# Kernel optimization log

Measured on AMD Instinct MI355X. Metric: run time of the kernel, lower is better.

The kernel has to match this reference:

```python
import math
import jax
import jax.numpy as jnp
from jax import lax
import numpy as np

D_MODEL = 2048
BATCH = 1
SEQ = 8192
DEPTH = 4

N_MEM = 256
Q_BLOCK = 128
RMS_EPS = 1e-6
NEG_INF = -1e30
MAX_POS_OFFSET = 1024

S5_WIDTH = 1024
S5_GROUP = 16
S5_GROUPS = S5_WIDTH // S5_GROUP
S5_STATE = 64
S5_DT_MIN = 1e-3
S5_DT_MAX = 1e-1

FOX_HEADS = 8
FOX_HEAD_DIM = 128
FOX_WIDTH = FOX_HEADS * FOX_HEAD_DIM
FOX_FORGET_BIAS = 2.0

MEM_HEADS = 4
MEM_HEAD_DIM = 128
MEM_WIDTH = MEM_HEADS * MEM_HEAD_DIM

MLA_HEADS = 8
MLA_Q_RANK = 512
MLA_KV_RANK = 512
MLA_NOPE = 128
MLA_ROPE = 64
MLA_V = 128
MLA_WIDTH = MLA_HEADS * MLA_V
ROPE_THETA = 10000.0

NSA_HEADS = 8
NSA_KV_GROUPS = 2
NSA_HEAD_DIM = 128
NSA_WIDTH = NSA_HEADS * NSA_HEAD_DIM
NSA_KV = NSA_KV_GROUPS * NSA_HEAD_DIM
NSA_CMP_LEN = 32
NSA_CMP_STRIDE = 16
NSA_CMP_HIDDEN = 256
NSA_SLC_BLOCK = 64
NSA_SLC_TOPK = 16
NSA_WINDOW = 512
FORCE_SCORE = 1e6

T5_BUCKETS = 32
T5_MAX_DIST = 1024

N_EVEN = (DEPTH + 1) // 2
N_ODD = DEPTH // 2
EVEN_SPLITS = (S5_WIDTH, S5_WIDTH, FOX_WIDTH, FOX_WIDTH, FOX_WIDTH, FOX_HEADS, FOX_WIDTH, MEM_WIDTH, MEM_WIDTH)
ODD_SPLITS = (MLA_Q_RANK, MLA_KV_RANK, MLA_ROPE, MLA_WIDTH, NSA_WIDTH, NSA_KV, NSA_KV, NSA_KV, NSA_KV, NSA_KV, NSA_KV, 3 * NSA_HEADS, NSA_WIDTH, MEM_WIDTH, MEM_WIDTH)
EVEN_IN = sum(EVEN_SPLITS)
ODD_IN = sum(ODD_SPLITS)
MIX_WIDTH = S5_WIDTH + FOX_WIDTH + MEM_WIDTH


def rms_norm(x, g):
    xf = x.astype(jnp.float32)
    y = xf * lax.rsqrt(jnp.mean(xf * xf, axis=-1, keepdims=True) + RMS_EPS)
    return (y * g.astype(jnp.float32)).astype(x.dtype)


def split_cols(h, sizes):
    return jnp.split(h, np.cumsum(sizes)[:-1].tolist(), axis=-1)


def rope(x, positions):
    half = x.shape[-1] // 2
    inv_freq = ROPE_THETA ** (-jnp.arange(half, dtype=jnp.float32) / half)
    ang = positions.astype(jnp.float32)[..., None] * inv_freq
    cos = jnp.cos(ang)[:, :, None, :]
    sin = jnp.sin(ang)[:, :, None, :]
    x1 = x[..., :half].astype(jnp.float32)
    x2 = x[..., half:].astype(jnp.float32)
    return jnp.concatenate([x1 * cos - x2 * sin, x1 * sin + x2 * cos], axis=-1).astype(x.dtype)


def t5_bucket(dist):
    n = jnp.maximum(dist, 0)
    max_exact = T5_BUCKETS // 2
    log_ratio = jnp.log(jnp.maximum(n, 1).astype(jnp.float32) / max_exact) / math.log(T5_MAX_DIST / max_exact)
    large = jnp.minimum(max_exact + (log_ratio * (T5_BUCKETS - max_exact)).astype(jnp.int32), T5_BUCKETS - 1)
    return jnp.where(n < max_exact, n, large)


def causal_block_attention(q, k, v, scale, log_decay=None):
    B_, L, H, _ = q.shape
    nblk = L // Q_BLOCK
    k_idx = jnp.arange(L)
    qb = q.reshape(B_, nblk, Q_BLOCK, H, -1).swapaxes(0, 1)
    cb = None if log_decay is None else log_decay.reshape(B_, nblk, Q_BLOCK, H).swapaxes(0, 1)
    ck = None if log_decay is None else log_decay.transpose(0, 2, 1)[:, :, None, :]

    def one_block(args):
        qi, ci, blk = args
        s = jnp.einsum('bqhd,bkhd->bhqk', qi, k, preferred_element_type=jnp.float32) * scale
        if ci is not None:
            s = s + ci.transpose(0, 2, 1)[..., None] - ck
        t = blk * Q_BLOCK + jnp.arange(Q_BLOCK)
        s = jnp.where(k_idx[None, :] <= t[:, None], s, NEG_INF)
        p = jax.nn.softmax(s, axis=-1)
        return jnp.einsum('bhqk,bkhd->bqhd', p.astype(v.dtype), v)

    o = lax.map(one_block, (qb, cb, jnp.arange(nblk)))
    return o.swapaxes(0, 1).reshape(B_, L, H, v.shape[-1])


def memory_attention(q, mem_kv):
    B_, L, _ = q.shape
    M = mem_kv.shape[1]
    qh = q.reshape(B_, L, MEM_HEADS, MEM_HEAD_DIM)
    km, vm = jnp.split(mem_kv, 2, axis=-1)
    km = km.reshape(B_, M, MEM_HEADS, MEM_HEAD_DIM)
    vm = vm.reshape(B_, M, MEM_HEADS, MEM_HEAD_DIM)
    s = jnp.einsum('blhd,bmhd->bhlm', qh, km, preferred_element_type=jnp.float32) * MEM_HEAD_DIM ** -0.5
    p = jax.nn.softmax(s, axis=-1)
    return jnp.einsum('bhlm,bmhd->blhd', p.astype(vm.dtype), vm).reshape(B_, L, MEM_WIDTH)


def s5_mixer(u, lam_re, lam_im, log_dt, b_re, b_im, c_re, c_im, d_skip, w_glu):
    f32 = jnp.float32
    B_, L, _ = u.shape
    uf = u.astype(f32).reshape(B_, L, S5_GROUPS, S5_GROUP)
    dt = jnp.exp(log_dt.astype(f32))[:, None]
    lr = lam_re.astype(f32)
    li = lam_im.astype(f32)
    mag = jnp.exp(lr * dt)
    ab_re = mag * jnp.cos(li * dt)
    ab_im = mag * jnp.sin(li * dt)
    den = lr * lr + li * li
    nr = ab_re - 1.0
    f_re = (nr * lr + ab_im * li) / den
    f_im = (ab_im * lr - nr * li) / den
    br = b_re.astype(f32)
    bim = b_im.astype(f32)
    bb_re = f_re[..., None] * br - f_im[..., None] * bim
    bb_im = f_re[..., None] * bim + f_im[..., None] * br
    bu_re = jnp.einsum('gpc,blgc->blgp', bb_re, uf)
    bu_im = jnp.einsum('gpc,blgc->blgp', bb_im, uf)
    a_re = jnp.broadcast_to(ab_re, bu_re.shape)
    a_im = jnp.broadcast_to(ab_im, bu_im.shape)

    def combine(e1, e2):
        a1r, a1i, b1r, b1i = e1
        a2r, a2i, b2r, b2i = e2
        return (a2r * a1r - a2i * a1i, a2r * a1i + a2i * a1r,
                a2r * b1r - a2i * b1i + b2r, a2r * b1i + a2i * b1r + b2i)

    _, _, xr, xi = lax.associative_scan(combine, (a_re, a_im, bu_re, bu_im), axis=1)
    y = (jnp.einsum('gcp,blgp->blgc', c_re.astype(f32), xr)
         - jnp.einsum('gcp,blgp->blgc', c_im.astype(f32), xi)
         + d_skip.astype(f32) * uf).reshape(B_, L, S5_WIDTH)
    z = jax.nn.gelu(y)
    z = z * jax.nn.sigmoid(z @ w_glu.astype(f32))
    return z.astype(u.dtype)


def mla_attention(c_q, c_kv, k_rope, positions, g_cq, g_ckv, w_uq, w_ukv):
    B_, L, _ = c_q.shape
    q = (rms_norm(c_q, g_cq) @ w_uq).reshape(B_, L, MLA_HEADS, MLA_NOPE + MLA_ROPE)
    q = jnp.concatenate([q[..., :MLA_NOPE], rope(q[..., MLA_NOPE:], positions)], axis=-1)
    kv = (rms_norm(c_kv, g_ckv) @ w_ukv).reshape(B_, L, MLA_HEADS, MLA_NOPE + MLA_V)
    kr = rope(k_rope[:, :, None, :], positions)
    k = jnp.concatenate([kv[..., :MLA_NOPE], jnp.broadcast_to(kr, (B_, L, MLA_HEADS, MLA_ROPE))], axis=-1)
    v = kv[..., MLA_NOPE:]
    o = causal_block_attention(q, k, v, (MLA_NOPE + MLA_ROPE) ** -0.5)
    return o.reshape(B_, L, MLA_WIDTH)


def nsa_attention(q, k_cmp, v_cmp, k_slc, v_slc, k_win, v_win, gate_logits, positions, t5_table, cmp_pe, cmp_w1, cmp_w2):
    f32 = jnp.float32
    B_, L, _ = q.shape
    G = NSA_KV_GROUPS
    R = NSA_HEADS // NSA_KV_GROUPS
    dh = NSA_HEAD_DIM
    scale = dh ** -0.5
    nblk = L // Q_BLOCK
    qh = q.reshape(B_, L, G, R, dh)
    k_cmp, v_cmp, k_slc, v_slc, k_win, v_win = [t.reshape(B_, L, G, dh) for t in (k_cmp, v_cmp, k_slc, v_slc, k_win, v_win)]
    gates = jax.nn.sigmoid(gate_logits.astype(f32)).reshape(B_, L, G, R, 3)

    n_cmp = (L - NSA_CMP_LEN) // NSA_CMP_STRIDE + 1
    cmp_idx = np.arange(n_cmp)[:, None] * NSA_CMP_STRIDE + np.arange(NSA_CMP_LEN)[None, :]

    def compress(t, pe, w1, w2):
        blocks = t[:, cmp_idx] + pe[None, None, :, None, :]
        blocks = blocks.transpose(0, 1, 3, 2, 4).reshape(B_, n_cmp, G, NSA_CMP_LEN * dh)
        return jax.nn.gelu(blocks @ w1) @ w2

    kc = compress(k_cmp, cmp_pe[0], cmp_w1[0], cmp_w2[0])
    vc = compress(v_cmp, cmp_pe[1], cmp_w1[1], cmp_w2[1])
    cmp_end = cmp_idx[:, -1]
    cmp_end_j = jnp.asarray(cmp_end)
    pos_cmp = positions[:, cmp_end]

    n_slc = L // NSA_SLC_BLOCK
    n_top = min(NSA_SLC_TOPK, n_slc)
    cs = np.arange(n_cmp) * NSA_CMP_STRIDE
    ss = np.arange(n_slc) * NSA_SLC_BLOCK
    ov = np.clip(np.minimum(cs[:, None] + NSA_CMP_LEN, ss[None, :] + NSA_SLC_BLOCK) - np.maximum(cs[:, None], ss[None, :]), 0, None) / NSA_CMP_LEN
    overlap = jnp.asarray(ov, jnp.float32)
    k_slc_g = k_slc.transpose(0, 2, 1, 3)
    v_slc_g = v_slc.transpose(0, 2, 1, 3)

    k_win_p = jnp.pad(k_win, ((0, 0), (NSA_WINDOW, 0), (0, 0), (0, 0)))
    v_win_p = jnp.pad(v_win, ((0, 0), (NSA_WINDOW, 0), (0, 0), (0, 0)))
# ... rest of the reference not shown
```

## Files before the change

kernel.hip:

```cpp
#include <hip/hip_runtime.h>
#include <hip/hip_cooperative_groups.h>
#include <cstdio>
#include <cstdint>
namespace cg = cooperative_groups;

typedef unsigned short bf16;
typedef short bf16x8 __attribute__((ext_vector_type(8)));
typedef float f32x16 __attribute__((ext_vector_type(16)));
typedef float f32x4 __attribute__((ext_vector_type(4)));
typedef __bf16 bf2v __attribute__((ext_vector_type(2)));
typedef float f2v __attribute__((ext_vector_type(2)));

#define DI __device__ __forceinline__
#define MFMA32(a, b, c) __builtin_amdgcn_mfma_f32_32x32x16_bf16((a), (b), (c), 0, 0, 0)

#ifndef LB2
#define LB2 2
#endif
#ifndef REP_PH
#define REP_PH -1
#endif
#ifndef PHM
#define PHM 1023
#endif
// ... 470 lines not shown
template <int DK>
struct KVPre {
  uint4 k[DK / 32];
  uint4 v[4];
  float aux;
};
constexpr int AT_VS = 25600;
constexpr int AT_AUX = 43008;
constexpr int AT_X0 = 43264;
constexpr int AT_IMP = AT_X0 + 12800;
constexpr int AT_SEL = AT_IMP + 16896;

template <int DK, bool PV, class SF, class PH>
DI void attn_tile(const bf16x8 (&qf)[DK / 16], f32x16 (&o)[4], float& m, float& l, const char* smem, SF sf, PH ph) {
  const int lane = otid() & 63, r = lane & 31, h = lane >> 5;
  const bf16* Ks = (const bf16*)smem;
  const bf16* Vs = (const bf16*)(smem + AT_VS);
  const float* auxs = (const float*)(smem + AT_AUX);
  f32x16 s[2];
#pragma unroll
  for (int kb = 0; kb < 2; ++kb) {
#pragma unroll
    for (int i = 0; i < 16; ++i) s[kb][i] = 0.f;
#pragma unroll
    for (int ks = 0; ks < DK / 16; ++ks) {
      bf16x8 a = *(const bf16x8*)(Ks + (kb * 32 + r) * (DK + 8) + ks * 16 + h * 8);
      s[kb] = MFMA32(a, qf[ks], s[kb]);
    }
  }
  float mx = m;
#pragma unroll
  for (int kb = 0; kb < 2; ++kb)
#pragma unroll
    for (int i = 0; i < 16; ++i) {
      int kl = kb * 32 + crow(i, h);
      float v = sf(s[kb][i], kl, auxs[kl]);
      s[kb][i] = v;
      mx = fmaxf(mx, v);
    }
  mx = fmaxf(mx, __shfl_xor(mx, 32));
  float alpha = ex2(m - mx);
  m = mx;
  float psum = 0.f;
#pragma unroll
  for (int kb = 0; kb < 2; ++kb)
#pragma unroll
    for (int i = 0; i < 16; ++i) {
      float pv = ex2(s[kb][i] - mx);
      s[kb][i] = pv;
      psum += pv;
    }
  l = l * alpha + psum;
  ph(0, s[0]);
  ph(1, s[1]);
  if (PV) {
    if (__builtin_amdgcn_ballot_w64(alpha != 1.f) != 0ull) {
#pragma unroll
      for (int d = 0; d < 4; ++d)
#pragma unroll
        for (int i = 0; i < 16; ++i) o[d][i] *= alpha;
    }
#pragma unroll
    for (int st = 0; st < 4; ++st) {
      const int kb = st >> 1, s2 = st & 1;
      uint4 pu;
      pu.x = pack2(s[kb][8 * s2 + 0], s[kb][8 * s2 + 1]);
      pu.y = pack2(s[kb][8 * s2 + 2], s[kb][8 * s2 + 3]);
      pu.z = pack2(s[kb][8 * s2 + 4], s[kb][8 * s2 + 5]);
      pu.w = pack2(s[kb][8 * s2 + 6], s[kb][8 * s2 + 7]);
      bf16x8 pf = __builtin_bit_cast(bf16x8, pu);
#pragma unroll
      for (int d = 0; d < 4; ++d) {
        const bf16* vp = Vs + (d * 32 + r) * 68 + st * 16 + 4 * h;
        uint2 lo = *(const uint2*)vp;
        uint2 hi = *(const uint2*)(vp + 8);
        uint4 vu = make_uint4(lo.x, lo.y, hi.x, hi.y);
        bf16x8 vf = __builtin_bit_cast(bf16x8, vu);
        o[d] = MFMA32(vf, pf, o[d]);
      }
    }
  }
}

struct NoHook { DI void operator()(int, const f32x16&) const {} };

template <int DK, bool PV, bool PF, class Ctx>
DI void attn_run(const bf16x8 (&qf)[DK / 16], f32x16 (&o)[4], float& m, float& l, const bf16* K1, int ldk1,
                 const bf16* K2, int ldk2, const bf16* Vt, int ldv, int first, Ctx& ctx, char* smem) {
  const int tid = otid();
  int tcur = first;
  if (tcur < 0) return;
  constexpr int CPR = DK / 8;
  constexpr int NKC = DK / 32;
  uint4 rk0, rk1, rk2, rk3, rk4 = make_uint4(0, 0, 0, 0), rk5 = make_uint4(0, 0, 0, 0), rv[4];
  float raux;
  bf16* Ks = (bf16*)smem;
  bf16* Vs = (bf16*)(smem + AT_VS);
  auto ldk = [&](int i, int key0) -> uint4 {
    int c = otid() + 256 * i;
    int row = c / CPR, cc = c % CPR;
    const bf16* src;
    if (DK == 128 || cc < 16) src = K1 + (size_t)(key0 + row) * ldk1 + cc * 8;
    else src = K2 + (size_t)(key0 + row) * ldk2 + (cc - 16) * 8;
    return *(const uint4*)src;
  };
  auto stk = [&](int i, const uint4& v) {
    int c = tid + 256 * i;
    int row = c / CPR, cc = c % CPR;
    *(uint4*)(Ks + row * (DK + 8) + cc * 8) = v;
  };
  auto gload = [&](int key0) {
    rk0 = ldk(0, key0); rk1 = ldk(1, key0); rk2 = ldk(2, key0); rk3 = ldk(3, key0);
    if (NKC > 4) { rk4 = ldk(4, key0); rk5 = ldk(5, key0); }
    const int tl = otid();
#pragma unroll
    for (int i = 0; i < 4; ++i) {
      int c = tl + 256 * i;
      int d = c >> 3, cc = c & 7;
      rv[i] = *(const uint4*)(Vt + (size_t)d * ldv + key0 + cc * 8);
    }
    raux = (tid < 64) ? ctx.aux(key0 + tid) : 0.f;
  };
  auto sstore = [&]() {
    stk(0, rk0); stk(1, rk1); stk(2, rk2); stk(3, rk3);
    if (NKC > 4) { stk(4, rk4); stk(5, rk5); }
#pragma unroll
    for (int i = 0; i < 4; ++i) {
      int c = tid + 256 * i;
      int d = c >> 3, cc = c & 7;
      uint2* dst = (uint2*)(Vs + d * 68 + cc * 8);
      dst[0] = make_uint2(rv[i].x, rv[i].y);
      dst[1] = make_uint2(rv[i].z, rv[i].w);
    }
    if (tid < 64) ((float*)(smem + AT_AUX))[tid] = raux;
  };
  if (PF) gload(tcur * 64);
  while (tcur >= 0) {
    __syncthreads();
    if (!PF) gload(tcur * 64);
    sstore();
    __syncthreads();
    int tnext = ctx.next(tcur);
    if (PF && tnext >= 0) gload(tnext * 64);
    if (!ctx.skip(tcur)) {
      const int tc = tcur;
      if (Ctx::HAS_FAST && ctx.fast(tc)) {
        attn_tile<DK, PV>(qf, o, m, l, smem,
                          [&](float s, int kl, float ax) { return ctx.score_fast(s, tc * 64 + kl, ax, tc); },
                          [&](int kb, const f32x16& pt) { ctx.hook(kb, pt, tc); });
      } else {
        attn_tile<DK, PV>(qf, o, m, l, smem,
                          [&](float s, int kl, float ax) { return ctx.score(s, tc * 64 + kl, ax, tc); },
                          [&](int kb, const f32x16& pt) { ctx.hook(kb, pt, tc); });
      }
    }
    tcur = tnext;
  }
}

template <int DK>
DI void load_q(bf16x8 (&qf)[DK / 16], const bf16* qrow, int h) {
#pragma unroll
  for (int ks = 0; ks < DK / 16; ++ks) qf[ks] = *(const bf16x8*)(qrow + ks * 16 + h * 8);
}
DI void zero_o(f32x16 (&o)[4]) {
#pragma unroll
  for (int d = 0; d < 4; ++d)
#pragma unroll
    for (int i = 0; i < 16; ++i) o[d][i] = 0.f;
}

struct CtxCausal {
  int tq, q0w, last; float sc;
  DI int next(int t) const { return t + 1 <= last ? t + 1 : -1; }
  DI float aux(int) const { return 0.f; }
  DI bool skip(int t) const { return t * 64 > q0w + 31; }
  DI float score(float s, int key, float, int) const { return key <= tq ? s * sc : NEG; }
  static constexpr bool HAS_FAST = true;
  DI bool fast(int t) const { return t * 64 + 63 <= q0w; }
  DI float score_fast(float s, int, float, int) const { return s * sc; }
  DI void hook(int, const f32x16&, int) const {}
};
struct CtxFox {
  int tq, q0w, last; float sc, cq; const float* cuml; const float* cpre;
  DI int next(int t) const { return t + 1 <= last ? t + 1 : -1; }
  DI float aux(int key) const { return cuml[key] + cpre[key >> 7]; }
  DI bool skip(int t) const { return t * 64 > q0w + 31; }
  DI float score(float s, int key, float ax, int) const { return key <= tq ? s * sc + (cq - ax) * LOG2E : NEG; }
  static constexpr bool HAS_FAST = true;
  DI bool fast(int t) const { return t * 64 + 63 <= q0w; }
  DI float score_fast(float s, int, float ax, int) const { return s * sc + (cq - ax) * LOG2E; }
  DI void hook(int, const f32x16&, int) const {}
};
struct CtxMem {
  float sc;
  DI int next(int t) const { return t + 1 < 4 ? t + 1 : -1; }
  DI float aux(int) const { return 0.f; }
  DI bool skip(int) const { return false; }
  DI float score(float s, int, float, int) const { return s * sc; }
  static constexpr bool HAS_FAST = false;
  DI bool fast(int) const { return false; }
  DI float score_fast(float s, int, float, int) const { return s * sc; }
  DI void hook(int, const f32x16&, int) const {}
};

DI void store_out_A(const f32x16 (&o)[4], float inv_l, const bf16* grow, bf16* orow, int h) {
#pragma unroll
  for (int d = 0; d < 4; ++d)
#pragma unroll
    for (int i4 = 0; i4 < 4; ++i4) {
      int dv0 = d * 32 + 8 * i4 + 4 * h;
      uint2 gu = *(const uint2*)(grow + dv0);
      float g0 = bflo(gu.x), g1 = bfhi(gu.x), g2 = bflo(gu.y), g3 = bfhi(gu.y);
      uint2 ou;
      ou.x = pack2(o[d][4 * i4 + 0] * inv_l * silu(g0), o[d][4 * i4 + 1] * inv_l * silu(g1));
      ou.y = pack2(o[d][4 * i4 + 2] * inv_l * silu(g2), o[d][4 * i4 + 3] * inv_l * silu(g3));
      *(uint2*)(orow + dv0) = ou;
    }
}

        struct CtxCmp {
          int tq, posq, last; float sc; const float* lutr; const int* pos; float invl; float* imp; int ql; bool p2;
          DI int next(int t) const { return t + 1 <= last ? t + 1 : -1; }
          DI float aux(int key) const { int n = key < 511 ? key : 510; return __int_as_float(pos[16 * n + 31]); }
          DI bool skip(int) const { return false; }
          DI float score(float s, int key, float ax, int) const {
            bool valid = (16 * key + 31 <= tq) && key < 511;
            int d = posq - __float_as_int(ax);
            d = d < 0 ? 0 : (d > 799 ? 799 : d);
            return valid ? s * sc + lutr[d] : NEG;
          }
          static constexpr bool HAS_FAST = false;
          DI bool fast(int) const { return false; }
          DI float score_fast(float s, int key, float ax, int t) const { return score(s, key, ax, t); }
          DI void hook(int kb, const f32x16& pt, int tc) const {
            if (!p2) return;
            const int lane = otid() & 63, h = lane >> 5, r = lane & 31;
#pragma unroll
            for (int gq = 0; gq < 4; ++gq) {
              float p3 = 0.5f * pt[4 * gq + 3];
              float vm = (pt[4 * gq] + pt[4 * gq + 1] + pt[4 * gq + 2] + p3) * invl;
              float vs = p3 * invl;
              vm += __shfl_xor(vm, 8); vm += __shfl_xor(vm, 16);
              vs += __shfl_xor(vs, 8); vs += __shfl_xor(vs, 16);
              int j = tc * 16 + kb * 8 + 2 * gq + h;
              if (r < 8) { atomicAdd(&imp[ql * 132 + j], vm); atomicAdd(&imp[ql * 132 + j + 1], vs); }
            }
          }
        };
struct CtxSlc {
  int tq, posq; float sc; const float* lutr; const int* pos; unsigned long long ulo, uhi, mlo, mhi;
  const int* posmax; float bfar; int q0;
  static constexpr bool HAS_FAST = false;
  DI bool fast(int t) const {
    return (t * 64 + 63 < q0) && (__builtin_amdgcn_ballot_w64(posq - posmax[t] < 799) == 0ull);
  }
  DI float score_fast(float s, int, float, int t) const { return mine(t) ? s * sc + bfar : NEG; }
  DI bool inu(int j) const {
    unsigned long long a = (ulo >> (j & 63)) & (j < 64 ? 1ull : 0ull);
    unsigned long long b = (uhi >> (j & 63)) & (j >= 64 ? 1ull : 0ull);
    return (a | b) != 0ull;
  }
  DI bool mine(int j) const {
    unsigned long long a = (mlo >> (j & 63)) & (j < 64 ? 1ull : 0ull);
    unsigned long long b = (mhi >> (j & 63)) & (j >= 64 ? 1ull : 0ull);
    return (a | b) != 0ull;
  }
  DI int next(int t) const { for (int j = t + 1; j < 128; ++j) if (inu(j)) return j; return -1; }
  DI float aux(int key) const { return __int_as_float(pos[key]); }
  DI bool skip(int t) const { return __builtin_amdgcn_ballot_w64(mine(t)) == 0ull; }
  DI float score(float s, int key, float ax, int t) const {
    bool valid = mine(t) && key <= tq;
    int d = posq - __float_as_int(ax);
    d = d < 0 ? 0 : (d > 799 ? 799 : d);
    return valid ? s * sc + lutr[d] : NEG;
  }
  DI void hook(int, const f32x16&, int) const {}
};
struct CtxWin {
  int tq, posq, last; float sc; const float* lutr; const int* pos;
  DI int next(int t) const { return t + 1 <= last ? t + 1 : -1; }
  DI float aux(int key) const { return __int_as_float(pos[key]); }
  DI bool skip(int) const { return false; }
  DI float score(float s, int key, float ax, int) const {
    bool valid = key <= tq && (tq - key) < 512;
    int d = posq - __float_as_int(ax);
    d = d < 0 ? 0 : (d > 799 ? 799 : d);
    return valid ? s * sc + lutr[d] : NEG;
  }
  static constexpr bool HAS_FAST = false;
  DI bool fast(int) const { return false; }
  DI float score_fast(float s, int key, float ax, int t) const { return score(s, key, ax, t); }
  DI void hook(int, const f32x16&, int) const {}
};

#define XB_TMO      128
#define XB_XCNT(j)  (256  + 64 * (j))
#define XB_XSUB(j)  (1280 + 64 * (j))
#define XB_XGEN(j)  (2304 + 64 * (j))
#define XB_TOP      3328
#define XB_TOPGEN   3392
#define XCD_BAR_WORDS 3456
#define XB_SPIN_CAP (1u << 18)
#define LAS __attribute__((address_space(3)))

__device__ __forceinline__ unsigned xb_ld(unsigned* p)              { return __hip_atomic_load(p, __ATOMIC_RELAXED, __HIP_MEMORY_SCOPE_AGENT); }
__device__ __forceinline__ unsigned xb_add(unsigned* p, unsigned v) { return __hip_atomic_fetch_add(p, v, __ATOMIC_RELAXED, __HIP_MEMORY_SCOPE_AGENT); }
__device__ __forceinline__ unsigned xb_xcc_id() { return (unsigned)__builtin_amdgcn_s_getreg((3 << 11) | 20) & 0xFu; }
#define XB_SPIN(cond, bar) do { unsigned _sp = 0; while (cond) { __builtin_amdgcn_s_sleep(1); \
    if ((++_sp & 255u) == 0u) { if (xb_ld(&(bar)[XB_TMO])) break; if (_sp > XB_SPIN_CAP) { atomicAdd(&(bar)[XB_TMO], 1u); break; } } } } while (0)

struct XcdBarrier {
    unsigned* bar; unsigned x;
    volatile LAS unsigned* st;
};

__device__ __forceinline__ XcdBarrier xcd_barrier_post(unsigned* bar, volatile LAS unsigned* st) {
    XcdBarrier b; b.bar = bar; b.x = xb_xcc_id(); b.st = st;
    if (threadIdx.x == 0) (void)xb_add(&bar[XB_XCNT(b.x)], 1u);
    return b;
}
__device__ __forceinline__ void xcd_barrier_complete(unsigned* bar, unsigned x, unsigned& nloc, unsigned& nx) {
    const unsigned G = gridDim.x * gridDim.y * gridDim.z;
    unsigned sum, cnt, mine, sp = 0u;
    for (;;) {
        sum = 0u; cnt = 0u; mine = 0u;
#pragma unroll
        for (unsigned j = 0; j < 16; ++j) { const unsigned c = xb_ld(&bar[XB_XCNT(j)]); sum += c; cnt += (c > 0u) ? 1u : 0u; mine = (j == x) ? c : mine; }
        if (sum == G) break;
        __builtin_amdgcn_s_sleep(1);
        if ((++sp & 255u) == 0u) { if (xb_ld(&bar[XB_TMO])) break; if (sp > XB_SPIN_CAP) { atomicAdd(&bar[XB_TMO], 1u); break; } }
    }
    nloc = mine > 0u ? mine : 1u; nx = cnt > 0u ? cnt : 1u;
}

__device__ __forceinline__ void xcd_barrier(const XcdBarrier& b) {
    asm volatile("s_waitcnt vmcnt(0)" ::: "memory");
    __syncthreads();
    if (threadIdx.x == 0) {
        unsigned* bar = b.bar;
        __builtin_amdgcn_s_waitcnt(0);
        unsigned nloc = b.st[0], nx = b.st[1];
        if (nloc == 0u) { xcd_barrier_complete(bar, b.x, nloc, nx); b.st[0] = nloc; b.st[1] = nx; }
        const unsigned old = xb_add(&bar[XB_XSUB(b.x)], 1u);
        const unsigned gen = old / nloc;
        if (old + 1u == (gen + 1u) * nloc) {
            __builtin_amdgcn_fence(__ATOMIC_RELEASE, "agent");
            asm volatile("s_waitcnt vmcnt(0)" ::: "memory");
            const unsigned og = xb_add(&bar[XB_TOP], 1u);
            const unsigned tg = og / nx;
            if (og + 1u == (tg + 1u) * nx) xb_add(&bar[XB_TOPGEN], 1u);
            else XB_SPIN(xb_ld(&bar[XB_TOPGEN]) == tg, bar);
            __builtin_amdgcn_fence(__ATOMIC_ACQUIRE, "agent");
            xb_add(&bar[XB_XGEN(b.x)], 1u);
            asm volatile("s_waitcnt vmcnt(0)" ::: "memory");
        } else {
            XB_SPIN(xb_ld(&bar[XB_XGEN(b.x)]) == gen, bar);
            __builtin_amdgcn_fence(__ATOMIC_ACQUIRE, "agent");
            asm volatile("s_waitcnt vmcnt(0)" ::: "memory");
        }
    }
    __syncthreads();
}


__global__ void __launch_bounds__(256, LB2) mega(Params p, int ph_lo, int ph_hi) {
  __shared__ __attribute__((aligned(16))) char smem[SM_TOTAL];
  __shared__ int s_task;
  __shared__ uint4 xb_words;
  if (threadIdx.x == 0) xb_words = make_uint4(0u, 0u, 0u, 0u);
  __syncthreads();
  XcdBarrier xbar = xcd_barrier_post((unsigned*)(p.ws + WS_BAR), (volatile LAS unsigned*)&xb_words);
  const int bid = blockIdx.x, nb = gridDim.x;

  for (int ph = ph_lo; ph <= ph_hi; ++ph) {
// ... 208 lines not shown
          const int t2 = t - n_mem;
          const int ch = t2 >> 4, gq = t2 & 15;
          float* us = (float*)smem;
          __syncthreads();
          for (int i = tid; i < 128 * 8; i += 256) {
            int tt = i >> 3, c8 = (i & 7) * 8;
            uint4 u = *(const uint4*)(P + (size_t)(ch * 128 + tt) * NPE + gq * 64 + c8);
            float* d = us + tt * 64 + c8;
            d[0] = bflo(u.x); d[1] = bfhi(u.x); d[2] = bflo(u.y); d[3] = bfhi(u.y);
            d[4] = bflo(u.z); d[5] = bfhi(u.z); d[6] = bflo(u.w); d[7] = bfhi(u.w);
          }
          __syncthreads();
          const float* S5P = (const float*)(ws + WS_S5P);
          const int gp = (gq * 4 + w) * 64 + lane;
          const float ar = S5P[gp], ai = S5P[4096 + gp];
          float bbr[16], bbi[16];
#pragma unroll
          for (int c = 0; c < 16; ++c) { bbr[c] = S5P[16384 + gp * 16 + c]; bbi[c] = S5P[16384 + 65536 + gp * 16 + c]; }
          float xr = 0.f, xi = 0.f;
          for (int tt = 0; tt < 128; ++tt) {
            const float* up = us + tt * 64 + w * 16;
            float bur = 0.f, bui = 0.f;
#pragma unroll
            for (int c = 0; c < 16; ++c) { float uv = up[c]; bur += bbr[c] * uv; bui += bbi[c] * uv; }
            float nxr = ar * xr - ai * xi + bur;
            float nxi = ar * xi + ai * xr + bui;
            xr = nxr; xi = nxi;
          }
          float2* E = (float2*)(ws + WS_S5E);
          E[(size_t)ch * 4096 + gp] = make_float2(xr, xi);
        } else if (t < n_mem + n_s5 + n_cum) {
          const int ch = t - n_mem - n_s5;
          const float* FL = (const float*)(ws + WS_FLOG);
          float* CUML = (float*)(ws + WS_CUML);
          float* CT = (float*)(ws + WS_CT);
#pragma unroll
          for (int hh = 0; hh < 2; ++hh) {
            const int head = w * 2 + hh;
            const float bf = p.fox_b_f[li * 8 + head];
            const int t0 = ch * 128 + lane * 2;
            float x0 = FL[(size_t)t0 * 8 + head] + bf, x1 = FL[(size_t)(t0 + 1) * 8 + head] + bf;
            float v0 = x0 >= 0.f ? -log1pf(expf(-x0)) : x0 - log1pf(expf(x0));
            float v1 = x1 >= 0.f ? -log1pf(expf(-x1)) : x1 - log1pf(expf(x1));
            float s = v0 + v1;
            float inc = s;
#pragma unroll
            for (int o = 1; o < 64; o <<= 1) {
              float n = __shfl_up(inc, o);
              if (lane >= o) inc += n;
            }
            float excl = inc - s;
            CUML[(size_t)head * L + t0] = excl + v0;
            CUML[(size_t)head * L + t0 + 1] = excl + v0 + v1;
            if (lane == 63) CT[head * 64 + ch] = inc;
          }
        } else {
          cvt_set_task(p, SET_OUT, layer, t - n_mem - n_s5 - n_cum, smem);
        }
      }
    }
    if ((PHM & 16) && sub == 2 && even) {
      const int n_fox = 512, n_s5 = 1024;
      for (;;) {
        const int t = fetch_task(CTR + ph);
        if (t >= n_fox + n_s5) break;
        if (t < n_fox) {
          const int qt = 63 - (t >> 3), head = t & 7;
          const int q0w = qt * 128 + w * 32, tq = q0w + r;
          float* cpre = (float*)(smem + AT_X0);
          __syncthreads();
          if (tid < 64) {
            const float* CT = (const float*)(ws + WS_CT) + head * 64;
            float acc = 0.f;
            for (int c = 0; c < tid; ++c) acc += CT[c];
            cpre[tid] = acc;
          }
          __syncthreads();
          const float* cuml = (const float*)(ws + WS_CUML) + (size_t)head * L;
          bf16x8 qf[8];
          load_q<128>(qf, P + (size_t)tq * NPE + 2048 + head * 128, h);
          f32x16 o[4];
          zero_o(o);
          float m = NEG, l = 0.f;
          CtxFox ctx{tq, q0w, 2 * qt + 1, 0.08838834764831845f * LOG2E, cuml[tq] + cpre[tq >> 7], cuml, cpre};
          attn_run<128, true, true>(qf, o, m, l, P + 3072 + head * 128, NPE, nullptr, 0,
                              (const bf16*)(ws + WS_VTFOX) + (size_t)head * 128 * L, L, 0, ctx, smem);
          float lt = l + __shfl_xor(l, 32);
          store_out_A(o, 1.f / lt, P + (size_t)tq * NPE + 5120 + head * 128, MIXED + (size_t)tq * MIXW + 1024 + head * 128, h);
        } else {
          const int t2 = t - n_fox;
          const int ch = t2 >> 4, gq = t2 & 15;
          float* us = (float*)smem;
          float* xs = (float*)(smem + 32768) + w * 16 * 132;
          __syncthreads();
          for (int i = tid; i < 128 * 8; i += 256) {
            int tt = i >> 3, c8 = (i & 7) * 8;
            uint4 u = *(const uint4*)(P + (size_t)(ch * 128 + tt) * NPE + gq * 64 + c8);
            float* d = us + tt * 64 + c8;
            d[0] = bflo(u.x); d[1] = bfhi(u.x); d[2] = bflo(u.y); d[3] = bfhi(u.y);
            d[4] = bflo(u.z); d[5] = bfhi(u.z); d[6] = bflo(u.w); d[7] = bfhi(u.w);
          }
          __syncthreads();
          const float* S5P = (const float*)(ws + WS_S5P);
          const int g = gq * 4 + w;
          const int gp = g * 64 + lane;
          const float ar = S5P[gp], ai = S5P[4096 + gp];
          const float atr = S5P[8192 + gp], ati = S5P[12288 + gp];
          float xr = 0.f, xi = 0.f;
          {
            const float2* E = (const float2*)(ws + WS_S5E) + gp;
#define CSTEP(e) { float nxr = atr * xr - ati * xi + e.x; float nxi = atr * xi + ati * xr + e.y; xr = nxr; xi = nxi; }
            int c = 0;
            for (; c + 8 <= ch; c += 8) {
              float2 e0 = E[(size_t)(c + 0) * 4096], e1 = E[(size_t)(c + 1) * 4096], e2 = E[(size_t)(c + 2) * 4096],
                     e3 = E[(size_t)(c + 3) * 4096], e4 = E[(size_t)(c + 4) * 4096], e5 = E[(size_t)(c + 5) * 4096],
                     e6 = E[(size_t)(c + 6) * 4096], e7 = E[(size_t)(c + 7) * 4096];
              CSTEP(e0) CSTEP(e1) CSTEP(e2) CSTEP(e3) CSTEP(e4) CSTEP(e5) CSTEP(e6) CSTEP(e7)
            }
            for (; c < ch; ++c) {
              float2 e = E[(size_t)c * 4096];
              CSTEP(e)
            }
#undef CSTEP
          }
          float bbr[16], bbi[16];
#pragma unroll
          for (int c = 0; c < 16; ++c) { bbr[c] = S5P[16384 + gp * 16 + c]; bbi[c] = S5P[16384 + 65536 + gp * 16 + c]; }
          const int chn = lane & 15, kq = lane >> 4;
          float cb[32];
          {
            const float* cre = p.c_re + ((size_t)li * 64 + g) * 1024 + chn * 64;
            const float* cim = p.c_im + ((size_t)li * 64 + g) * 1024 + chn * 64;
#pragma unroll
            for (int ks = 0; ks < 16; ++ks) { cb[ks] = cre[4 * ks + kq]; cb[16 + ks] = -cim[4 * ks + kq]; }
          }
          const float dsk = p.s5_d[li * 1024 + g * 16 + chn];
          bf16* Z = (bf16*)(ws + WS_Z);
          for (int sc = 0; sc < 8; ++sc) {
#pragma unroll 4
            for (int tt = 0; tt < 16; ++tt) {
              const float* up = us + (sc * 16 + tt) * 64 + w * 16;
              float bur = 0.f, bui = 0.f;
#pragma unroll
              for (int c = 0; c < 16; ++c) { float uv = up[c]; bur += bbr[c] * uv; bui += bbi[c] * uv; }
              float nxr = ar * xr - ai * xi + bur;
              float nxi = ar * xi + ai * xr + bui;
              xr = nxr; xi = nxi;
              xs[tt * 132 + lane] = xr;
              xs[tt * 132 + 64 + lane] = xi;
            }
            __syncthreads();
            f32x4 y = {0.f, 0.f, 0.f, 0.f};
#pragma unroll
            for (int ks = 0; ks < 32; ++ks) {
              float a = xs[chn * 132 + 4 * ks + kq];
              y = __builtin_amdgcn_mfma_f32_16x16x4f32(a, cb[ks], y, 0, 0, 0);
            }
#pragma unroll
            for (int i = 0; i < 4; ++i) {
              int tt = 4 * kq + i;
              float uv = us[(sc * 16 + tt) * 64 + w * 16 + chn];
              float yy = y[i] + dsk * uv;
              Z[(size_t)(ch * 128 + sc * 16 + tt) * 1024 + g * 16 + chn] = f2bf(gelu_t(yy));
            }
            __syncthreads();
          }
        }
// ... 191 lines not shown
          else {
            float lr = logf((float)n / 16.f) / 4.1588830833596715f;
            b = 16 + (int)(lr * 16.f);
            if (b > 31) b = 31;
          }
          lut[i] = p.t5[b * 8 + g * 4 + rr] * LOG2E;
        }
        for (int i = tid; i < 32 * 132; i += 256) imp[i] = 0.f;
        __syncthreads();
        const float* lutr = lut + hr * 800;
        bf16x8 qf[8];
        load_q<128>(qf, P + (size_t)tq * NPO + 2048 + head * 128, h);
        const float sc = 0.08838834764831845f * LOG2E;
        f32x16 o[4];
        float* orow = NSAO + (size_t)tq * 1024 + head * 128;

        const int ncv = min(q0 / 16 + 1, 511);
        const int last_c = (ncv - 1) >> 6;
        float m = NEG, l = 0.f;
        CtxCmp cc{tq, posq, last_c, sc, lutr, pos, 0.f, imp, ql, false};
        zero_o(o);
        const bf16* KCg = (const bf16*)(ws + WS_KC) + (size_t)g * 512 * 128;
        const bf16* VCg = (const bf16*)(ws + WS_VCT) + (size_t)g * 128 * 512;
        attn_run<128, false, false>(qf, o, m, l, KCg, 128, nullptr, 0, VCg, 512, 0, cc, smem);
        float lt = l + __shfl_xor(l, 32);
        const bool has_c = m > -1e29f;
        float m2 = has_c ? m : 0.f;
        float invl = has_c ? 1.f / lt : 0.f;
        cc.invl = invl; cc.p2 = true;
        float l2 = 0.f;
        attn_run<128, true, false>(qf, o, m2, l2, KCg, 128, nullptr, 0, VCg, 512, 0, cc, smem);
        {
          float gs = sigm(GT[(size_t)tq * 24 + head * 3 + 0]) * invl;
#pragma unroll
          for (int d = 0; d < 4; ++d)
#pragma unroll
            for (int i4 = 0; i4 < 4; ++i4) {
              int dv0 = d * 32 + 8 * i4 + 4 * h;
              float4 v = make_float4(o[d][4 * i4] * gs, o[d][4 * i4 + 1] * gs, o[d][4 * i4 + 2] * gs, o[d][4 * i4 + 3] * gs);
              *(float4*)(orow + dv0) = v;
            }
        }
        __syncthreads();
        for (int q8 = 0; q8 < 8; ++q8) {
          const int qq = w * 8 + q8;
          const int tt = q0 + qq;
          const int cur = tt >> 6;
          const float* ip = imp + qq * 132;
          const int j0 = lane, j1 = lane + 64;
          const bool v0 = j0 <= cur, v1 = j1 <= cur;
          const bool f0 = (j0 == 0) || (j0 == cur) || (j0 == cur - 1);
          const bool f1 = (j1 == cur) || (j1 == cur - 1);
          const int nforced = cur == 0 ? 1 : (cur == 1 ? 2 : 3);
          const int nfree = 16 - nforced;
          const float a0 = ip[j0], a1 = ip[j1];
          int r0 = 0, r1 = 0;
          for (int jj = 0; jj <= cur; ++jj) {
            bool fj = (jj == 0) || (jj == cur) || (jj == cur - 1);
            if (fj) continue;
            float vj = ip[jj];
            r0 += (vj > a0 || (vj == a0 && jj < j0)) ? 1 : 0;
            r1 += (vj > a1 || (vj == a1 && jj < j1)) ? 1 : 0;
          }
          bool s0 = v0 && (f0 || r0 < nfree);
          bool s1 = v1 && (f1 || r1 < nfree);
          unsigned long long b0 = __ballot(s0), b1 = __ballot(s1);
          if (lane == 0) {
            sel[qq * 4 + 0] = (unsigned)b0; sel[qq * 4 + 1] = (unsigned)(b0 >> 32);
            sel[qq * 4 + 2] = (unsigned)b1; sel[qq * 4 + 3] = (unsigned)(b1 >> 32);
          }
        }
        __syncthreads();
        unsigned un0, un1, un2, un3;
        {
          un0 = sel[r * 4 + 0]; un1 = sel[r * 4 + 1]; un2 = sel[r * 4 + 2]; un3 = sel[r * 4 + 3];
#pragma unroll
          for (int of = 1; of < 32; of <<= 1) {
            un0 |= __shfl_xor(un0, of); un1 |= __shfl_xor(un1, of); un2 |= __shfl_xor(un2, of); un3 |= __shfl_xor(un3, of);
          }
          un0 = __builtin_amdgcn_readfirstlane(un0); un1 = __builtin_amdgcn_readfirstlane(un1);
          un2 = __builtin_amdgcn_readfirstlane(un2); un3 = __builtin_amdgcn_readfirstlane(un3);
        }
        {
          CtxSlc cs{tq, posq, sc, lutr, pos, (unsigned long long)un0 | ((unsigned long long)un1 << 32),
                    (unsigned long long)un2 | ((unsigned long long)un3 << 32),
                    (unsigned long long)sel[ql * 4] | ((unsigned long long)sel[ql * 4 + 1] << 32),
                    (unsigned long long)sel[ql * 4 + 2] | ((unsigned long long)sel[ql * 4 + 3] << 32),
                    (const int*)(ws + WS_POSMAX), lutr[799], q0};
          zero_o(o);
          m = NEG; l = 0.f;
          attn_run<128, true, false>(qf, o, m, l, P + 3584 + g * 128, NPO, nullptr, 0,
                              (const bf16*)(ws + WS_VTSLC) + (size_t)g * 128 * L, L, 0, cs, smem);
          lt = l + __shfl_xor(l, 32);
          float gs = sigm(GT[(size_t)tq * 24 + head * 3 + 1]) / lt;
#pragma unroll
          for (int d = 0; d < 4; ++d)
#pragma unroll
            for (int i4 = 0; i4 < 4; ++i4) {
              int dv0 = d * 32 + 8 * i4 + 4 * h;
              float4 v = *(float4*)(orow + dv0);
              v.x += o[d][4 * i4] * gs; v.y += o[d][4 * i4 + 1] * gs; v.z += o[d][4 * i4 + 2] * gs; v.w += o[d][4 * i4 + 3] * gs;
              *(float4*)(orow + dv0) = v;
            }
        }
        {
          const int kfirst = q0 - 511 > 0 ? (q0 - 511) >> 6 : 0;
          CtxWin cwn{tq, posq, (q0 + 31) >> 6, sc, lutr, pos};
          zero_o(o);
          m = NEG; l = 0.f;
          attn_run<128, true, false>(qf, o, m, l, P + 4096 + g * 128, NPO, nullptr, 0,
                              (const bf16*)(ws + WS_VTWIN) + (size_t)g * 128 * L, L, kfirst, cwn, smem);
          lt = l + __shfl_xor(l, 32);
          float gs = sigm(GT[(size_t)tq * 24 + head * 3 + 2]) / lt;
          const bf16* grow = P + (size_t)tq * NPO + 4608 + head * 128;
          bf16* mrow = MIXED + (size_t)tq * MIXW + 1024 + head * 128;
#pragma unroll
          for (int d = 0; d < 4; ++d)
#pragma unroll
            for (int i4 = 0; i4 < 4; ++i4) {
              int dv0 = d * 32 + 8 * i4 + 4 * h;
              float4 v = *(float4*)(orow + dv0);
              v.x += o[d][4 * i4] * gs; v.y += o[d][4 * i4 + 1] * gs; v.z += o[d][4 * i4 + 2] * gs; v.w += o[d][4 * i4 + 3] * gs;
              uint2 gu = *(const uint2*)(grow + dv0);
              uint2 ou;
              ou.x = pack2(v.x * silu(bflo(gu.x)), v.y * silu(bfhi(gu.x)));
              ou.y = pack2(v.z * silu(bflo(gu.y)), v.w * silu(bfhi(gu.y)));
              *(uint2*)(mrow + dv0) = ou;
            }
        }
      }
    }
    if ((PHM & 512) && sub == 4) {
      const float* hin = layer == 0 ? p.x : hbuf;
      for (int t = vb; t < 64 * 8; t += nb) {
        int tm, tn;
        tile_map(t, 8, tm, tn);
        const int m0 = tm * 128;
        int n0 = tn * 256;
        ALin af{MIXED + (size_t)m0 * MIXW, MIXW};
        gemm_tile2(af, (const bf16*)(ws + WS_WOUT) + (size_t)n0 * MIXW, MIXW, MIXW, smem, n0, 2, [&](const float* Cs) {
          const int tid2 = otid();
#pragma unroll
          for (int j = 0; j < 16; ++j) {
            int c = tid2 + 256 * j;
            int row = c >> 5, cc = (c & 31) * 4;
            float4 a = *(const float4*)(Cs + row * 132 + cc);
            float4 hv = *(const float4*)(hin + (size_t)(m0 + row) * DM + n0 + cc);
            hv.x += a.x; hv.y += a.y; hv.z += a.z; hv.w += a.w;
            *(float4*)(hbuf + (size_t)(m0 + row) * DM + n0 + cc) = hv;
          }
        });
      }
    }
    }
  }
}

extern "C" void kernel_launch(void* const* d_in, const int* in_sizes, int n_in, void* d_out, int out_size, void* d_ws,
                              size_t ws_size, hipStream_t stream) {
  Params p{};
  p.x = (const float*)d_in[0]; p.mem = (const float*)d_in[1]; p.pos = (const int*)d_in[2];
  p.norm_g = (const float*)d_in[3]; p.mem_norm_g = (const float*)d_in[4]; p.final_norm_g = (const float*)d_in[5];
  p.t5 = (const float*)d_in[6]; p.w_out = (const float*)d_in[7]; p.mem_w_kv = (const float*)d_in[8];
  p.even_w_in = (const float*)d_in[9]; p.lam_re = (const float*)d_in[10]; p.lam_im = (const float*)d_in[11];
  p.log_dt = (const float*)d_in[12]; p.b_re = (const float*)d_in[13]; p.b_im = (const float*)d_in[14];
  p.c_re = (const float*)d_in[15]; p.c_im = (const float*)d_in[16]; p.s5_d = (const float*)d_in[17];
  p.w_glu = (const float*)d_in[18]; p.fox_b_f = (const float*)d_in[19]; p.odd_w_in = (const float*)d_in[20];
  p.g_cq = (const float*)d_in[21]; p.g_ckv = (const float*)d_in[22]; p.w_uq = (const float*)d_in[23];
  p.w_ukv = (const float*)d_in[24]; p.cmp_pe = (const float*)d_in[25]; p.cmp_w1 = (const float*)d_in[26];
  p.cmp_w2 = (const float*)d_in[27];
  p.out = (float*)d_out; p.ws = (char*)d_ws;
  if (ws_size < WS_END) fprintf(stderr, "workspace too small: %zu < %zu\n", ws_size, (size_t)WS_END);
  static int grid_blocks = 0;
  if (!grid_blocks) {
    int dev = 0, cus = 0, per_cu = 0;
// ... 22 lines not shown
```

Measured before the change: 5.674 ms.

## Add specialized attention tile with folded score constants and split NSA selection far tiles

Adds a specialized attention tile routine that folds the scale and a per-tile constant into a single FMA before exp2. It takes the row max on raw scores when the bias is uniform, and it skips the O rescale when alpha is 1 across the wave. FoX precomputes the log2-scaled cumulative forget term in aux, so unmasked tiles only do FMA-minus-aux. Memory attention and far NSA selected blocks use this fast path. NSA selection attention is split into two passes, near blocks with the full bias path and far blocks with a constant bias, so far tiles avoid per-element LUT lookups. The trade-off is more code paths and an extra attn_run invocation, and it relies on the FoX cq term cancelling in softmax.

```diff
diff --git a/kernel.hip b/kernel.hip
--- a/kernel.hip
+++ b/kernel.hip
@@ -576,6 +576,83 @@
   }
 }
 
+template <int DK, int FM>
+DI void attn_tile_c(const bf16x8 (&qf)[DK / 16], f32x16 (&o)[4], float& m, float& l, const char* smem, float sc, float c) {
+  const int lane = otid() & 63, r = lane & 31, h = lane >> 5;
+  const bf16* Ks = (const bf16*)smem;
+  const bf16* Vs = (const bf16*)(smem + AT_VS);
+  const float* auxs = (const float*)(smem + AT_AUX);
+  f32x16 s[2];
+#pragma unroll
+  for (int kb = 0; kb < 2; ++kb) {
+#pragma unroll
+    for (int i = 0; i < 16; ++i) s[kb][i] = 0.f;
+#pragma unroll
+    for (int ks = 0; ks < DK / 16; ++ks) {
+      bf16x8 a = *(const bf16x8*)(Ks + (kb * 32 + r) * (DK + 8) + ks * 16 + h * 8);
+      s[kb] = MFMA32(a, qf[ks], s[kb]);
+    }
+  }
+  float mx;
+  if (FM == 2) {
+    mx = m;
+#pragma unroll
+    for (int kb = 0; kb < 2; ++kb)
+#pragma unroll
+      for (int i = 0; i < 16; ++i) {
+        float v = __builtin_fmaf(s[kb][i], sc, -auxs[kb * 32 + crow(i, h)]);
+        s[kb][i] = v;
+        mx = fmaxf(mx, v);
+      }
+  } else {
+    float rm = s[0][0];
+#pragma unroll
+    for (int kb = 0; kb < 2; ++kb)
+#pragma unroll
+      for (int i = 0; i < 16; ++i) rm = fmaxf(rm, s[kb][i]);
+    mx = fmaxf(m, __builtin_fmaf(rm, sc, c));
+  }
+  mx = fmaxf(mx, __shfl_xor(mx, 32));
+  const float alpha = ex2(m - mx);
+  m = mx;
+  float psum = 0.f;
+  const float off = c - mx;
+#pragma unroll
+  for (int kb = 0; kb < 2; ++kb)
+#pragma unroll
+    for (int i = 0; i < 16; ++i) {
+      float pv = (FM == 2) ? ex2(s[kb][i] - mx) : ex2(__builtin_fmaf(s[kb][i], sc, off));
+      s[kb][i] = pv;
+      psum += pv;
+    }
+  l = l * alpha + psum;
+  if (__builtin_amdgcn_ballot_w64(alpha != 1.f) != 0ull) {
+#pragma unroll
+    for (int d = 0; d < 4; ++d)
+#pragma unroll
+      for (int i = 0; i < 16; ++i) o[d][i] *= alpha;
+  }
+#pragma unroll
+  for (int st = 0; st < 4; ++st) {
+    const int kb = st >> 1, s2 = st & 1;
+    uint4 pu;
+    pu.x = pack2(s[kb][8 * s2 + 0], s[kb][8 * s2 + 1]);
+    pu.y = pack2(s[kb][8 * s2 + 2], s[kb][8 * s2 + 3]);
+    pu.z = pack2(s[kb][8 * s2 + 4], s[kb][8 * s2 + 5]);
+    pu.w = pack2(s[kb][8 * s2 + 6], s[kb][8 * s2 + 7]);
+    bf16x8 pf = __builtin_bit_cast(bf16x8, pu);
+#pragma unroll
+    for (int d = 0; d < 4; ++d) {
+      const bf16* vp = Vs + (d * 32 + r) * 68 + st * 16 + 4 * h;
+      uint2 lo = *(const uint2*)vp;
+      uint2 hi = *(const uint2*)(vp + 8);
+      uint4 vu = make_uint4(lo.x, lo.y, hi.x, hi.y);
+      bf16x8 vf = __builtin_bit_cast(bf16x8, vu);
+      o[d] = MFMA32(vf, pf, o[d]);
+    }
+  }
+}
+
 struct NoHook { DI void operator()(int, const f32x16&) const {} };
 
 template <int DK, bool PV, bool PF, class Ctx>
@@ -638,11 +715,9 @@
     if (PF && tnext >= 0) gload(tnext * 64);
     if (!ctx.skip(tcur)) {
       const int tc = tcur;
-      if (Ctx::HAS_FAST && ctx.fast(tc)) {
-        attn_tile<DK, PV>(qf, o, m, l, smem,
-                          [&](float s, int kl, float ax) { return ctx.score_fast(s, tc * 64 + kl, ax, tc); },
-                          [&](int kb, const f32x16& pt) { ctx.hook(kb, pt, tc); });
-      } else {
+      if (Ctx::FMODE != 0 && (Ctx::ALWAYS_FAST || ctx.fast(tc))) {
+        attn_tile_c<DK, (Ctx::FMODE == 2 ? 2 : 1)>(qf, o, m, l, smem, ctx.sc, ctx.fconst(tc));
+      } else if (!Ctx::ALWAYS_FAST) {
         attn_tile<DK, PV>(qf, o, m, l, smem,
                           [&](float s, int kl, float ax) { return ctx.score(s, tc * 64 + kl, ax, tc); },
                           [&](int kb, const f32x16& pt) { ctx.hook(kb, pt, tc); });
@@ -670,20 +745,22 @@
   DI float aux(int) const { return 0.f; }
   DI bool skip(int t) const { return t * 64 > q0w + 31; }
   DI float score(float s, int key, float, int) const { return key <= tq ? s * sc : NEG; }
-  static constexpr bool HAS_FAST = true;
+  static constexpr int FMODE = 1;
+  static constexpr bool ALWAYS_FAST = false;
   DI bool fast(int t) const { return t * 64 + 63 <= q0w; }
-  DI float score_fast(float s, int, float, int) const { return s * sc; }
+  DI float fconst(int) const { return 0.f; }
   DI void hook(int, const f32x16&, int) const {}
 };
 struct CtxFox {
-  int tq, q0w, last; float sc, cq; const float* cuml; const float* cpre;
+  int tq, q0w, last; float sc; const float* cuml; const float* cpre;
   DI int next(int t) const { return t + 1 <= last ? t + 1 : -1; }
-  DI float aux(int key) const { return cuml[key] + cpre[key >> 7]; }
+  DI float aux(int key) const { return (cuml[key] + cpre[key >> 7]) * LOG2E; }
   DI bool skip(int t) const { return t * 64 > q0w + 31; }
-  DI float score(float s, int key, float ax, int) const { return key <= tq ? s * sc + (cq - ax) * LOG2E : NEG; }
-  static constexpr bool HAS_FAST = true;
+  DI float score(float s, int key, float ax, int) const { return key <= tq ? s * sc - ax : NEG; }
+  static constexpr int FMODE = 2;
+  static constexpr bool ALWAYS_FAST = false;
   DI bool fast(int t) const { return t * 64 + 63 <= q0w; }
-  DI float score_fast(float s, int, float ax, int) const { return s * sc + (cq - ax) * LOG2E; }
+  DI float fconst(int) const { return 0.f; }
   DI void hook(int, const f32x16&, int) const {}
 };
 struct CtxMem {
@@ -692,9 +769,10 @@
   DI float aux(int) const { return 0.f; }
   DI bool skip(int) const { return false; }
   DI float score(float s, int, float, int) const { return s * sc; }
-  static constexpr bool HAS_FAST = false;
-  DI bool fast(int) const { return false; }
-  DI float score_fast(float s, int, float, int) const { return s * sc; }
+  static constexpr int FMODE = 1;
+  static constexpr bool ALWAYS_FAST = true;
+  DI bool fast(int) const { return true; }
+  DI float fconst(int) const { return 0.f; }
   DI void hook(int, const f32x16&, int) const {}
 };
 
@@ -724,9 +802,10 @@
             d = d < 0 ? 0 : (d > 799 ? 799 : d);
             return valid ? s * sc + lutr[d] : NEG;
           }
-          static constexpr bool HAS_FAST = false;
+          static constexpr int FMODE = 0;
+          static constexpr bool ALWAYS_FAST = false;
           DI bool fast(int) const { return false; }
-          DI float score_fast(float s, int key, float ax, int t) const { return score(s, key, ax, t); }
+          DI float fconst(int) const { return 0.f; }
           DI void hook(int kb, const f32x16& pt, int tc) const {
             if (!p2) return;
             const int lane = otid() & 63, h = lane >> 5, r = lane & 31;
@@ -744,12 +823,8 @@
         };
 struct CtxSlc {
   int tq, posq; float sc; const float* lutr; const int* pos; unsigned long long ulo, uhi, mlo, mhi;
-  const int* posmax; float bfar; int q0;
-  static constexpr bool HAS_FAST = false;
-  DI bool fast(int t) const {
-    return (t * 64 + 63 < q0) && (__builtin_amdgcn_ballot_w64(posq - posmax[t] < 799) == 0ull);
-  }
-  DI float score_fast(float s, int, float, int t) const { return mine(t) ? s * sc + bfar : NEG; }
+  const int* posmax; int pqmin, q0;
+  DI bool farj(int j) const { return (j * 64 + 63 < q0) && (pqmin - posmax[j] >= 799); }
   DI bool inu(int j) const {
     unsigned long long a = (ulo >> (j & 63)) & (j < 64 ? 1ull : 0ull);
     unsigned long long b = (uhi >> (j & 63)) & (j >= 64 ? 1ull : 0ull);
@@ -760,7 +835,7 @@
     unsigned long long b = (mhi >> (j & 63)) & (j >= 64 ? 1ull : 0ull);
     return (a | b) != 0ull;
   }
-  DI int next(int t) const { for (int j = t + 1; j < 128; ++j) if (inu(j)) return j; return -1; }
+  DI int next(int t) const { for (int j = t + 1; j < 128; ++j) if (inu(j) && !farj(j)) return j; return -1; }
   DI float aux(int key) const { return __int_as_float(pos[key]); }
   DI bool skip(int t) const { return __builtin_amdgcn_ballot_w64(mine(t)) == 0ull; }
   DI float score(float s, int key, float ax, int t) const {
@@ -769,6 +844,33 @@
     d = d < 0 ? 0 : (d > 799 ? 799 : d);
     return valid ? s * sc + lutr[d] : NEG;
   }
+  static constexpr int FMODE = 0;
+  static constexpr bool ALWAYS_FAST = false;
+  DI bool fast(int) const { return false; }
+  DI float fconst(int) const { return 0.f; }
+  DI void hook(int, const f32x16&, int) const {}
+};
+struct CtxSlcFar {
+  float sc, bfar; unsigned long long ulo, uhi, mlo, mhi; const int* posmax; int pqmin, q0;
+  DI bool farj(int j) const { return (j * 64 + 63 < q0) && (pqmin - posmax[j] >= 799); }
+  DI bool inu(int j) const {
+    unsigned long long a = (ulo >> (j & 63)) & (j < 64 ? 1ull : 0ull);
+    unsigned long long b = (uhi >> (j & 63)) & (j >= 64 ? 1ull : 0ull);
+    return (a | b) != 0ull;
+  }
+  DI bool mine(int j) const {
+    unsigned long long a = (mlo >> (j & 63)) & (j < 64 ? 1ull : 0ull);
+    unsigned long long b = (mhi >> (j & 63)) & (j >= 64 ? 1ull : 0ull);
+    return (a | b) != 0ull;
+  }
+  DI int next(int t) const { for (int j = t + 1; j < 128; ++j) if (inu(j) && farj(j)) return j; return -1; }
+  DI float aux(int) const { return 0.f; }
+  DI bool skip(int t) const { return __builtin_amdgcn_ballot_w64(mine(t)) == 0ull; }
+  DI float score(float s, int, float, int t) const { return mine(t) ? s * sc + bfar : NEG; }
+  static constexpr int FMODE = 1;
+  static constexpr bool ALWAYS_FAST = true;
+  DI bool fast(int) const { return true; }
+  DI float fconst(int t) const { return mine(t) ? bfar : NEG; }
   DI void hook(int, const f32x16&, int) const {}
 };
 struct CtxWin {
@@ -782,9 +884,10 @@
     d = d < 0 ? 0 : (d > 799 ? 799 : d);
     return valid ? s * sc + lutr[d] : NEG;
   }
-  static constexpr bool HAS_FAST = false;
+  static constexpr int FMODE = 0;
+  static constexpr bool ALWAYS_FAST = false;
   DI bool fast(int) const { return false; }
-  DI float score_fast(float s, int key, float ax, int t) const { return score(s, key, ax, t); }
+  DI float fconst(int) const { return 0.f; }
   DI void hook(int, const f32x16&, int) const {}
 };
 
@@ -1159,7 +1262,7 @@
           f32x16 o[4];
           zero_o(o);
           float m = NEG, l = 0.f;
-          CtxFox ctx{tq, q0w, 2 * qt + 1, 0.08838834764831845f * LOG2E, cuml[tq] + cpre[tq >> 7], cuml, cpre};
+          CtxFox ctx{tq, q0w, 2 * qt + 1, 0.08838834764831845f * LOG2E, cuml, cpre};
           attn_run<128, true, true>(qf, o, m, l, P + 3072 + head * 128, NPE, nullptr, 0,
                               (const bf16*)(ws + WS_VTFOX) + (size_t)head * 128 * L, L, 0, ctx, smem);
           float lt = l + __shfl_xor(l, 32);
@@ -1517,15 +1620,25 @@
           un2 = __builtin_amdgcn_readfirstlane(un2); un3 = __builtin_amdgcn_readfirstlane(un3);
         }
         {
-          CtxSlc cs{tq, posq, sc, lutr, pos, (unsigned long long)un0 | ((unsigned long long)un1 << 32),
-                    (unsigned long long)un2 | ((unsigned long long)un3 << 32),
-                    (unsigned long long)sel[ql * 4] | ((unsigned long long)sel[ql * 4 + 1] << 32),
-                    (unsigned long long)sel[ql * 4 + 2] | ((unsigned long long)sel[ql * 4 + 3] << 32),
-                    (const int*)(ws + WS_POSMAX), lutr[799], q0};
+          const unsigned long long ulo = (unsigned long long)un0 | ((unsigned long long)un1 << 32);
+          const unsigned long long uhi = (unsigned long long)un2 | ((unsigned long long)un3 << 32);
+          const unsigned long long mlo = (unsigned long long)sel[ql * 4] | ((unsigned long long)sel[ql * 4 + 1] << 32);
+          const unsigned long long mhi = (unsigned long long)sel[ql * 4 + 2] | ((unsigned long long)sel[ql * 4 + 3] << 32);
+          int pqmin = pos[q0];
+          for (int q = 1; q < 32; ++q) pqmin = min(pqmin, pos[q0 + q]);
+          const int* posmax = (const int*)(ws + WS_POSMAX);
           zero_o(o);
           m = NEG; l = 0.f;
-          attn_run<128, true, false>(qf, o, m, l, P + 3584 + g * 128, NPO, nullptr, 0,
-                              (const bf16*)(ws + WS_VTSLC) + (size_t)g * 128 * L, L, 0, cs, smem);
+          {
+            CtxSlc cs{tq, posq, sc, lutr, pos, ulo, uhi, mlo, mhi, posmax, pqmin, q0};
+            attn_run<128, true, false>(qf, o, m, l, P + 3584 + g * 128, NPO, nullptr, 0,
+                                       (const bf16*)(ws + WS_VTSLC) + (size_t)g * 128 * L, L, cs.next(-1), cs, smem);
+          }
+          {
+            CtxSlcFar cf{sc, lutr[799], ulo, uhi, mlo, mhi, posmax, pqmin, q0};
+            attn_run<128, true, false>(qf, o, m, l, P + 3584 + g * 128, NPO, nullptr, 0,
+                                       (const bf16*)(ws + WS_VTSLC) + (size_t)g * 128 * L, L, cf.next(-1), cf, smem);
+          }
           lt = l + __shfl_xor(l, 32);
           float gs = sigm(GT[(size_t)tq * 24 + head * 3 + 1]) / lt;
 #pragma unroll
```

Measured after the change: 5.373 ms. -5.3%, faster.
